# Kernel optimization log

Measured on AMD Instinct MI355X. Metric: run time of the kernel, lower is better.

## Reference

```python
"""Hybrid streaming encoder trunk (YOCO-style dual path), one inference step for two request groups.

Layers 0..N_A-1 (mixer A): macaron half-step SwiGLU -> multi-scale causal pooling mixer -> macaron half-step SwiGLU.
Layers N_A..DEPTH-1 (mixer B): macaron half-step SwiGLU -> multi-head latent attention reading ONE shared
compressed latent / decoupled rotary key computed from the stream after the last A layer -> macaron half-step SwiGLU.
All token mixing is chunk-causal with CHUNK = 64.

Inputs:
  x_prompt    (BATCH, SEQ, D_MODEL)         first SEQ frames of BATCH new streams (positions 0..SEQ-1)
  x_sample    (DEC_BATCH, DEC_SEQ, D_MODEL) next frames of DEC_BATCH running streams (positions PAST_LEN..)
  state_pool  (N_A, DEC_BATCH, POOL_STATE, D_MODEL) last 15 normed pooling-mixer input rows per A layer
  cache_ckv   (DEC_BATCH, PAST_LEN, KV_LORA)   shared MLA compressed latent rows of the cached frames
  cache_krope (DEC_BATCH, PAST_LEN, QK_ROPE)   shared MLA decoupled rotary key rows (normed, rotated)
  followed by the weights.
Output tuple:
  (y_prompt (BATCH, SEQ, D_MODEL),
   y_sample (DEC_BATCH, DEC_SEQ, D_MODEL),
   new_pool_prompt (N_A, BATCH, POOL_STATE, D_MODEL),
   new_pool_sample (N_A, DEC_BATCH, POOL_STATE, D_MODEL),
   new_ckv_prompt (BATCH, SEQ, KV_LORA),
   new_krope_prompt (BATCH, SEQ, QK_ROPE),
   new_ckv_sample (DEC_BATCH, DEC_SEQ, KV_LORA),
   new_krope_sample (DEC_BATCH, DEC_SEQ, QK_ROPE))
"""
import jax, jax.numpy as jnp
from jax import lax

D_MODEL = 1024
BATCH = 32
SEQ = 2048
DEPTH = 4
DEC_BATCH = 8
DEC_SEQ = 32
PAST_LEN = 1024

CHUNK = 64
N_A = DEPTH // 2
N_B = DEPTH - N_A
POOL_WINDOWS = (2, 4, 8, 16)
N_POOL_GROUPS = len(POOL_WINDOWS)
POOL_GROUP = D_MODEL // N_POOL_GROUPS
POOL_STATE = max(POOL_WINDOWS) - 1
N_HEADS = D_MODEL // 128
QK_NOPE = 128
QK_ROPE = 64
V_HEAD = 128
KV_LORA = D_MODEL // 4
Q_LORA = 3 * D_MODEL // 8
D_FF = ((8 * D_MODEL // 3 + 127) // 128) * 128
ROPE_BASE = 10000.0
Q_BLOCK = 128
EPS = 1e-6
ATTN_SCALE = (QK_NOPE + QK_ROPE) ** -0.5


def rms_norm(x, g):
    xf = x.astype(jnp.float32)
    y = xf * lax.rsqrt(jnp.mean(xf * xf, axis=-1, keepdims=True) + EPS)
    return (y * g.astype(jnp.float32)).astype(x.dtype)


def swiglu(h, w_in, w_out):
    gate, up = jnp.split(h @ w_in, 2, axis=-1)
    return (jax.nn.silu(gate) * up) @ w_out


def rope(x, pos):
    half = x.shape[-1] // 2
    inv = ROPE_BASE ** (-(jnp.arange(0, x.shape[-1], 2, dtype=jnp.float32) / x.shape[-1]))
    ang = pos.astype(jnp.float32)[:, None] * inv[None, :]
    cos = jnp.cos(ang)[None, :, None, :]
    sin = jnp.sin(ang)[None, :, None, :]
    xf = x.astype(jnp.float32)
    x1, x2 = xf[..., :half], xf[..., half:]
    return jnp.concatenate([x1 * cos - x2 * sin, x2 * cos + x1 * sin], axis=-1).astype(x.dtype)


def pool_mix(h, prev, start, w_pool, scale):
    B, S, _ = h.shape
    ext = jnp.concatenate([prev.astype(h.dtype), h], axis=1)
    pos_ext = start - POOL_STATE + jnp.arange(POOL_STATE + S)
    extf = jnp.where((pos_ext >= 0)[None, :, None], ext.astype(jnp.float32), 0.0)
    cs = jnp.concatenate([jnp.zeros((B, 1, D_MODEL), jnp.float32), jnp.cumsum(extf, axis=1)], axis=1)
    pos = start + jnp.arange(S)
    end = cs[:, POOL_STATE + 1:]
    hf = h.astype(jnp.float32)
    diffs = []
    for g, w in enumerate(POOL_WINDOWS):
        lo, hi = g * POOL_GROUP, (g + 1) * POOL_GROUP
        begin = cs[:, POOL_STATE + 1 - w:POOL_STATE + 1 - w + S, lo:hi]
        cnt = jnp.minimum(pos + 1, w).astype(jnp.float32)[None, :, None]
        diffs.append((end[..., lo:hi] - begin) / cnt - hf[..., lo:hi])
    d = jnp.stack(diffs, axis=2).astype(h.dtype)
    out = jnp.einsum('bsgc,gcd->bsgd', d, w_pool).reshape(B, S, D_MODEL)
    return out * scale, ext[:, -POOL_STATE:]


def mla_shared_latent(x, pos, kv_norm, w_dkv, c_norm, w_kr, kr_norm):
    h = rms_norm(x, kv_norm)
    c = rms_norm(h @ w_dkv, c_norm)
    kr = rope(rms_norm(h @ w_kr, kr_norm)[:, :, None, :], pos)[:, :, 0]
    return c, kr


def mla_shared_kv(c_all, w_uk, kn_norm, w_uv):
    B, T, _ = c_all.shape
    k_nope = rms_norm((c_all @ w_uk).reshape(B, T, N_HEADS, QK_NOPE), kn_norm)
    v = (c_all @ w_uv).reshape(B, T, N_HEADS, V_HEAD)
    return k_nope, v


def mla_attend(h, pos, start, P, k_nope, k_rope, v, w_dq, q_lat_norm, w_uq, qn_norm, qr_norm, w_o):
    B, S, _ = h.shape
    q_lat = rms_norm(h @ w_dq, q_lat_norm)
    q = (q_lat @ w_uq).reshape(B, S, N_HEADS, QK_NOPE + QK_ROPE)
    q_nope = rms_norm(q[..., :QK_NOPE], qn_norm)
    q_rope = rope(rms_norm(q[..., QK_NOPE:], qr_norm), pos)
    outs = []
    for qb in range(-(-S // Q_BLOCK)):
        q0 = qb * Q_BLOCK
        q1 = min(S, q0 + Q_BLOCK)
        nk = P + q1
        s = (jnp.einsum('bqhd,bkhd->bhqk', q_nope[:, q0:q1], k_nope[:, :nk], preferred_element_type=jnp.float32)
             + jnp.einsum('bqhr,bkr->bhqk', q_rope[:, q0:q1], k_rope[:, :nk], preferred_element_type=jnp.float32)) * ATTN_SCALE
        qc = (start + jnp.arange(q0, q1)) // CHUNK
        kc = (start - P + jnp.arange(nk)) // CHUNK
        s = jnp.where((kc[None, :] <= qc[:, None])[None, None], s, -jnp.inf)
        p = jax.nn.softmax(s, axis=-1)
        outs.append(jnp.einsum('bhqk,bkhd->bqhd', p.astype(v.dtype), v[:, :nk]))
    o = jnp.concatenate(outs, axis=1).reshape(B, S, N_HEADS * V_HEAD)
    return o @ w_o


def trunk(x, pool_prev, ckv_past, kr_past, start,
          ffn1_norm, ffn1_w_in, ffn1_w_out, mix_norm, ffn2_norm, ffn2_w_in, ffn2_w_out,
          pool_w, pool_scale, kv_norm, w_dkv, c_norm, w_kr, kr_norm, w_uk, kn_norm, w_uv,
          w_dq, q_lat_norm, w_uq, qn_norm, qr_norm, w_o):
    B, S, _ = x.shape
    P = ckv_past.shape[1]
    pos = start + jnp.arange(S, dtype=jnp.int32)
    new_pool = []
    c_new = kr_new = k_nope = k_rope = v = None
    for layer in range(DEPTH):
        if layer == N_A:
            c_new, kr_new = mla_shared_latent(x, pos, kv_norm, w_dkv, c_norm, w_kr, kr_norm)
            c_all = jnp.concatenate([ckv_past.astype(c_new.dtype), c_new], axis=1)
            k_rope = jnp.concatenate([kr_past.astype(kr_new.dtype), kr_new], axis=1)
            k_nope, v = mla_shared_kv(c_all, w_uk, kn_norm, w_uv)
        x = x + 0.5 * swiglu(rms_norm(x, ffn1_norm[layer]), ffn1_w_in[layer], ffn1_w_out[layer])
        h = rms_norm(x, mix_norm[layer])
        if layer < N_A:
            m, st = pool_mix(h, pool_prev[layer], start, pool_w[layer], pool_scale[layer])
            new_pool.append(st)
        else:
            i = layer - N_A
            m = mla_attend(h, pos, start, P, k_nope, k_rope, v, w_dq[i], q_lat_norm[i], w_uq[i],
                           qn_norm[i], qr_norm[i], w_o[i])
        x = x + m
        x = x + 0.5 * swiglu(rms_norm(x, ffn2_norm[layer]), ffn2_w_in[layer], ffn2_w_out[layer])
    return x, jnp.stack(new_pool, axis=0), c_new, kr_new


def setup_inputs(seed: int = 0) -> dict:
    key = jax.random.key(seed)
    ks = jax.random.split(key, 40)
    f32 = jnp.float32
    nrm = lambda k, shape, s: jax.random.normal(k, shape, f32) * s
    gain = lambda k, shape: 1.0 + 0.01 * jax.random.normal(k, shape, f32)
    HQ = N_HEADS * (QK_NOPE + QK_ROPE)
    return {
        'x_prompt': nrm(ks[0], (BATCH, SEQ, D_MODEL), 1.0),
        'x_sample': nrm(ks[1], (DEC_BATCH, DEC_SEQ, D_MODEL), 1.0),
        'state_pool': nrm(ks[2], (N_A, DEC_BATCH, POOL_STATE, D_MODEL), 1.0),
        'cache_ckv': nrm(ks[3], (DEC_BATCH, PAST_LEN, KV_LORA), 1.0),
        'cache_krope': nrm(ks[4], (DEC_BATCH, PAST_LEN, QK_ROPE), 1.0),
        'ffn1_norm': gain(ks[5], (DEPTH, D_MODEL)),
        'ffn1_w_in': nrm(ks[6], (DEPTH, D_MODEL, 2 * D_FF), D_MODEL ** -0.5),
        'ffn1_w_out': nrm(ks[7], (DEPTH, D_FF, D_MODEL), D_FF ** -0.5),
        'mix_norm': gain(ks[8], (DEPTH, D_MODEL)),
        'ffn2_norm': gain(ks[9], (DEPTH, D_MODEL)),
        'ffn2_w_in': nrm(ks[10], (DEPTH, D_MODEL, 2 * D_FF), D_MODEL ** -0.5),
        'ffn2_w_out': nrm(ks[11], (DEPTH, D_FF, D_MODEL), D_FF ** -0.5),
        'pool_w': nrm(ks[12], (N_A, N_POOL_GROUPS, POOL_GROUP, POOL_GROUP), POOL_GROUP ** -0.5),
        'pool_scale': 0.5 + 0.05 * jax.random.normal(ks[13], (N_A, D_MODEL), f32),
        'kv_norm': gain(ks[14], (D_MODEL,)),
        'w_dkv': nrm(ks[15], (D_MODEL, KV_LORA), D_MODEL ** -0.5),
        'c_norm': gain(ks[16], (KV_LORA,)),
        'w_kr': nrm(ks[17], (D_MODEL, QK_ROPE), D_MODEL ** -0.5),
        'kr_norm': gain(ks[18], (QK_ROPE,)),
        'w_uk': nrm(ks[19], (KV_LORA, N_HEADS * QK_NOPE), KV_LORA ** -0.5),
        'kn_norm': gain(ks[20], (QK_NOPE,)),
        'w_uv': nrm(ks[21], (KV_LORA, N_HEADS * V_HEAD), KV_LORA ** -0.5),
        'w_dq': nrm(ks[22], (N_B, D_MODEL, Q_LORA), D_MODEL ** -0.5),
        'q_lat_norm': gain(ks[23], (N_B, Q_LORA)),
        'w_uq': nrm(ks[24], (N_B, Q_LORA, HQ), Q_LORA ** -0.5),
        'qn_norm': gain(ks[25], (N_B, QK_NOPE)),
        'qr_norm': gain(ks[26], (N_B, QK_ROPE)),
        'w_o': nrm(ks[27], (N_B, N_HEADS * V_HEAD, D_MODEL), (N_HEADS * V_HEAD) ** -0.5),
    }


def reference(x_prompt, x_sample, state_pool, cache_ckv, cache_krope,
              ffn1_norm, ffn1_w_in, ffn1_w_out, mix_norm, ffn2_norm, ffn2_w_in, ffn2_w_out,
              pool_w, pool_scale, kv_norm, w_dkv, c_norm, w_kr, kr_norm, w_uk, kn_norm, w_uv,
              w_dq, q_lat_norm, w_uq, qn_norm, qr_norm, w_o):
    Bp = x_prompt.shape[0]
    pool_prev_p = jnp.zeros((N_A, Bp, POOL_STATE, D_MODEL), x_prompt.dtype)
    ckv_prev_p = jnp.zeros((Bp, 0, KV_LORA), x_prompt.dtype)
    kr_prev_p = jnp.zeros((Bp, 0, QK_ROPE), x_prompt.dtype)
    y_prompt, new_pool_prompt, new_ckv_prompt, new_krope_prompt = trunk(
        x_prompt, pool_prev_p, ckv_prev_p, kr_prev_p, 0,
        ffn1_norm, ffn1_w_in, ffn1_w_out, mix_norm, ffn2_norm, ffn2_w_in, ffn2_w_out,
        pool_w, pool_scale, kv_norm, w_dkv, c_norm, w_kr, kr_norm, w_uk, kn_norm, w_uv,
        w_dq, q_lat_norm, w_uq, qn_norm, qr_norm, w_o)
    y_sample, new_pool_sample, new_ckv_sample, new_krope_sample = trunk(
        x_sample, state_pool, cache_ckv, cache_krope, cache_ckv.shape[1],
        ffn1_norm, ffn1_w_in, ffn1_w_out, mix_norm, ffn2_norm, ffn2_w_in, ffn2_w_out,
        pool_w, pool_scale, kv_norm, w_dkv, c_norm, w_kr, kr_norm, w_uk, kn_norm, w_uv,
        w_dq, q_lat_norm, w_uq, qn_norm, qr_norm, w_o)
    return (y_prompt, y_sample, new_pool_prompt, new_pool_sample,
            new_ckv_prompt, new_krope_prompt, new_ckv_sample, new_krope_sample)
```

## Files before the change

### kernel.hip

```cpp
#include <hip/hip_runtime.h>
#include <hip/hip_cooperative_groups.h>
#include <cstdio>
#include <cstdint>
namespace cg = cooperative_groups;

#define LAS __attribute__((address_space(3)))
typedef unsigned short bf16_t;
typedef short bf16x8 __attribute__((ext_vector_type(8)));
typedef float f32x4 __attribute__((ext_vector_type(4)));
typedef float f32x2 __attribute__((ext_vector_type(2)));
typedef float f32x16 __attribute__((ext_vector_type(16)));
typedef unsigned u32x4 __attribute__((ext_vector_type(4)));
typedef unsigned u32x2 __attribute__((ext_vector_type(2)));

constexpr int DM = 1024, FF = 2816, TP = 65536, TS = 256, T = TP + TS, SEQ = 2048, NBATCH = 32, DBATCH = 8, DSEQ = 32, PAST = 1024;
constexpr int SKEY = 1088;
constexpr int TALL = TP + DBATCH * SKEY;
constexpr int KVL = 256, QL = 384, HQ = 1536, NH = 8, LATW = 320;
constexpr float EPS = 1e-6f;
constexpr int NTHREADS = 512;
constexpr int LDS_BYTES = 131072 + 1024;

constexpr size_t OUT_Y = 0;
constexpr size_t OUT_POOL_P = (size_t)T * DM;
constexpr size_t OUT_POOL_S = OUT_POOL_P + (size_t)2 * 32 * 15 * 1024;
constexpr size_t OUT_CKV_P = OUT_POOL_S + (size_t)2 * 8 * 15 * 1024;
constexpr size_t OUT_KR_P = OUT_CKV_P + (size_t)TP * 256;
constexpr size_t OUT_CKV_S = OUT_KR_P + (size_t)TP * 64;
constexpr size_t OUT_KR_S = OUT_CKV_S + (size_t)TS * 256;

constexpr size_t SZ_WIN = (size_t)5632 * 1024 * 2, SZ_WOUT = (size_t)1024 * 2816 * 2;
constexpr size_t WS_WIN = 0;
constexpr size_t WS_WOUT = WS_WIN + 8 * SZ_WIN;
constexpr size_t WS_WPOOL = WS_WOUT + 8 * SZ_WOUT;
constexpr size_t WS_WDKV = WS_WPOOL + (size_t)2 * 1024 * 256 * 2;
constexpr size_t WS_WUK = WS_WDKV + (size_t)512 * 1024 * 2;
constexpr size_t WS_WUV = WS_WUK + (size_t)1024 * 256 * 2;
constexpr size_t WS_WDQ = WS_WUV + (size_t)1024 * 256 * 2;
constexpr size_t WS_WUQ = WS_WDQ + (size_t)2 * 512 * 1024 * 2;
// ... 304 lines not shown
        const int gt = c * NTHREADS + tid, NGT = G * NTHREADS;
        const u32x4 z = (u32x4){0u, 0u, 0u, 0u};
        u32x4* d0 = (u32x4*)((bf16_t*)(ws + WS_WDKV) + (size_t)320 * 1024);
        for (int i = gt; i < 192 * 1024 / 8; i += NGT) d0[i] = z;
        for (int q = 0; q < 2; ++q) { u32x4* d1 = (u32x4*)((bf16_t*)(ws + WS_WDQ) + (size_t)q * 512 * 1024 + (size_t)384 * 1024);
            for (int i = gt; i < 128 * 1024 / 8; i += NGT) d1[i] = z; }
        float* ct = (float*)(ws + WS_ROPE); float* st = ct + 2048 * 32;
        for (int i = gt; i < 2048 * 32; i += NGT) {
            const int pos = i >> 5, j = i & 31;
            const float inv = exp2f(-(float)j * 0.41524101186092029f);
            const float rev = (float)pos * inv * 0.15915494309189535f;
            const float fr = rev - floorf(rev);
            ct[i] = __builtin_amdgcn_cosf(fr); st[i] = __builtin_amdgcn_sinf(fr);
        }
    }
    {
        bf16_t* xb = (bf16_t*)(ws + WS_XB); float* ssq = (float*)(ws + WS_SSQ);
        for (int row = gw; row < T; row += NGW) {
            const float* xr = (row < TP) ? p.in[0] + (size_t)row * DM : p.in[1] + (size_t)(row - TP) * DM;
            float s = 0.f;
#pragma unroll
            for (int j = 0; j < 4; ++j) {
                const f32x4 v = *(const f32x4*)(xr + 4 * lane + 256 * j);
                s += (v[0] * v[0] + v[1] * v[1]) + (v[2] * v[2] + v[3] * v[3]);
                u32x2 w; w.x = cvt_pk_bf16(v[0], v[1]); w.y = cvt_pk_bf16(v[2], v[3]);
                *(u32x2*)(xb + (size_t)row * DM + 4 * lane + 256 * j) = w;
            }
            s = wave_sum(s);
            if (lane < 16) ssq[(size_t)lane * T + row] = (lane == 0) ? s : 0.f;
        }
    }
}

__device__ __forceinline__ void pool_prep(const Params& p, int layer, const float* ssq, LAS unsigned char* lds, int G, int c) {
    int tid = threadIdx.x; asm volatile("" : "+v"(tid));
    LAS float* lrs = (LAS float*)lds;
    const float* x = p.out;
    const float* gain = p.in[8] + layer * DM;
    bf16_t* Dp = (bf16_t*)(p.ws + WS_D);
    const int col = 2 * tid, grp = tid >> 7, w = 2 << grp;
    const f32x2 g2 = *(const f32x2*)(gain + col);
    for (int item = c; item < 2048 + 8; item += G) {
        const bool samp = item >= 2048;
        int b, s0, S, rowbase, start;
        if (!samp) { b = item >> 6; s0 = (item & 63) * 32; rowbase = b * SEQ; S = SEQ; start = 0; }
        else { b = item - 2048; s0 = 0; rowbase = TP + b * DSEQ; S = DSEQ; start = PAST; }
        if (tid < 47) {
            const int s = s0 - 15 + tid; float r = 0.f;
            if (s >= 0) { const int row = rowbase + s; float sum = 0.f;
#pragma unroll
                for (int j = 0; j < 16; ++j) sum += ssq[(size_t)j * T + row];
                r = fast_rsqrt(sum * (1.0f / 1024.0f) + EPS); }
            lrs[tid] = r;
        }
        __syncthreads();
        const float* prev = p.in[2] + ((size_t)(layer * DBATCH + b) * 15) * DM;
        auto hrow = [&](int s) -> f32x2 {
            if (s >= 0) { const f32x2 v = *(const f32x2*)(x + (size_t)(rowbase + s) * DM + col); const float r = lrs[s - s0 + 15]; return (f32x2){v.x * r * g2.x, v.y * r * g2.y}; }
            if (samp) return *(const f32x2*)(prev + (size_t)(15 + s) * DM + col);
            return (f32x2){0.f, 0.f};
        };
        f32x2 sum = (f32x2){0.f, 0.f};
        for (int j = 1; j < w; ++j) { const f32x2 h = hrow(s0 - j); sum += h; }
        float* opool = samp ? p.out + OUT_POOL_S + ((size_t)(layer * DBATCH + b) * 15) * DM : p.out + OUT_POOL_P + ((size_t)(layer * NBATCH + b) * 15) * DM;
        for (int s = s0; s < s0 + 32; ++s) {
            const f32x2 hs = hrow(s); sum += hs;
            const int pos = start + s; const int cnt = (pos + 1 < w) ? pos + 1 : w;
            const float ic = 1.0f / (float)cnt;
            const f32x2 d = (f32x2){sum.x * ic - hs.x, sum.y * ic - hs.y};
            *(unsigned*)(Dp + ((size_t)grp * T + rowbase + s) * 256 + (col & 255)) = cvt_pk_bf16(d.x, d.y);
            if (s >= S - 15) *(f32x2*)(opool + (size_t)(s - (S - 15)) * DM + col) = hs;
            const f32x2 ho = hrow(s - w + 1); sum -= ho;
        }
        __syncthreads();
    }
}

__device__ __forceinline__ void latent_norm(const Params& p, int G, int c) {
    int tid = threadIdx.x; asm volatile("" : "+v"(tid));
    const int lane = tid & 63, wave = tid >> 6;
    const int gw = c * 8 + wave, NGW = G * 8;
    const float* raw = (const float*)(p.ws + WS_LATRAW);
    bf16_t* call = (bf16_t*)(p.ws + WS_CALL); bf16_t* krb = (bf16_t*)(p.ws + WS_KR);
    const float* ct = (const float*)(p.ws + WS_ROPE); const float* st = ct + 2048 * 32;
    const f32x4 cg4 = *(const f32x4*)(p.in[16] + 4 * lane);
    const float kg = p.in[18][lane];
    for (int row = gw; row < T; row += NGW) {
        const float* rr = raw + (size_t)row * LATW;
        const f32x4 v = *(const f32x4*)(rr + 4 * lane);
        const float kv = rr[256 + lane];
        const float sc = wave_sum((v[0] * v[0] + v[1] * v[1]) + (v[2] * v[2] + v[3] * v[3]));
        const float sk = wave_sum(kv * kv);
        const float rc = fast_rsqrt(sc * (1.0f / 256.0f) + EPS), rk = fast_rsqrt(sk * (1.0f / 64.0f) + EPS);
        const f32x4 cv = (f32x4){v[0] * rc * cg4[0], v[1] * rc * cg4[1], v[2] * rc * cg4[2], v[3] * rc * cg4[3]};
        const float kn = kv * rk * kg;
        int pos, krow; float* oc; float* ok;
        if (row < TP) { pos = row & (SEQ - 1); krow = row; oc = p.out + OUT_CKV_P + (size_t)row * 256; ok = p.out + OUT_KR_P + (size_t)row * 64; }
        else { const int r2 = row - TP, b = r2 >> 5, s = r2 & 31; pos = PAST + s; krow = TP + b * SKEY + PAST + s; oc = p.out + OUT_CKV_S + (size_t)r2 * 256; ok = p.out + OUT_KR_S + (size_t)r2 * 64; }
        const float other = __shfl_xor(kn, 32);
        const float cs = ct[pos * 32 + (lane & 31)], sn = st[pos * 32 + (lane & 31)];
        const float ko = (lane < 32) ? (kn * cs - other * sn) : (kn * cs + other * sn);
        *(f32x4*)(oc + 4 * lane) = cv;
        ok[lane] = ko;
        u32x2 w; w.x = cvt_pk_bf16(cv[0], cv[1]); w.y = cvt_pk_bf16(cv[2], cv[3]);
        *(u32x2*)(call + (size_t)krow * 256 + 4 * lane) = w;
        const float kon = __shfl_down(ko, 1);
        if ((lane & 1) == 0) *(unsigned*)(krb + (size_t)krow * 64 + lane) = cvt_pk_bf16(ko, kon);
    }
    for (int r = gw; r < DBATCH * SKEY; r += NGW) {
        const int b = r / SKEY, t = r % SKEY; const int krow = TP + r;
        if (t >= PAST && t < PAST + DSEQ) continue;
        u32x2 w = (u32x2){0u, 0u}; unsigned kw = 0u;
        if (t < PAST) {
            const f32x4 v = *(const f32x4*)(p.in[3] + ((size_t)b * PAST + t) * 256 + 4 * lane);
            w.x = cvt_pk_bf16(v[0], v[1]); w.y = cvt_pk_bf16(v[2], v[3]);
            if (lane < 32) { const f32x2 k2 = *(const f32x2*)(p.in[4] + ((size_t)b * PAST + t) * 64 + 2 * lane); kw = cvt_pk_bf16(k2.x, k2.y); }
        }
        *(u32x2*)(call + (size_t)krow * 256 + 4 * lane) = w;
        if (lane < 32) *(unsigned*)(krb + (size_t)krow * 64 + 2 * lane) = kw;
    }
}

__device__ __forceinline__ void k_assemble(const Params& p, int G, int c) {
    int tid = threadIdx.x; asm volatile("" : "+v"(tid));
    const int lane = tid & 63, wave = tid >> 6;
    const int gw = c * 8 + wave, NGW = G * 8;
    bf16_t* kn = (bf16_t*)(p.ws + WS_KN);
    const float* g = p.in[20] + (lane & 7) * 16;
    float gg[16];
#pragma unroll
    for (int i = 0; i < 16; ++i) gg[i] = g[i];
    for (int row = gw; row < TALL; row += NGW) {
        u32x4* ptr = (u32x4*)(kn + (size_t)row * 1024 + lane * 16);
        const u32x4 a = ptr[0], b = ptr[1];
        float v[16];
        v[0] = bflo(a.x); v[1] = bfhi(a.x); v[2] = bflo(a.y); v[3] = bfhi(a.y); v[4] = bflo(a.z); v[5] = bfhi(a.z); v[6] = bflo(a.w); v[7] = bfhi(a.w);
        v[8] = bflo(b.x); v[9] = bfhi(b.x); v[10] = bflo(b.y); v[11] = bfhi(b.y); v[12] = bflo(b.z); v[13] = bfhi(b.z); v[14] = bflo(b.w); v[15] = bfhi(b.w);
        float s = 0.f;
#pragma unroll
        for (int i = 0; i < 16; ++i) s += v[i] * v[i];
        s += __shfl_xor(s, 1); s += __shfl_xor(s, 2); s += __shfl_xor(s, 4);
        const float r = fast_rsqrt(s * (1.0f / 128.0f) + EPS);
        u32x4 oa, ob;
        oa.x = cvt_pk_bf16(v[0] * r * gg[0], v[1] * r * gg[1]); oa.y = cvt_pk_bf16(v[2] * r * gg[2], v[3] * r * gg[3]);
        oa.z = cvt_pk_bf16(v[4] * r * gg[4], v[5] * r * gg[5]); oa.w = cvt_pk_bf16(v[6] * r * gg[6], v[7] * r * gg[7]);
        ob.x = cvt_pk_bf16(v[8] * r * gg[8], v[9] * r * gg[9]); ob.y = cvt_pk_bf16(v[10] * r * gg[10], v[11] * r * gg[11]);
        ob.z = cvt_pk_bf16(v[12] * r * gg[12], v[13] * r * gg[13]); ob.w = cvt_pk_bf16(v[14] * r * gg[14], v[15] * r * gg[15]);
        ptr[0] = oa; ptr[1] = ob;
    }
}

__device__ __forceinline__ void qlat_norm(const Params& p, int G, int c) {
    int tid = threadIdx.x; asm volatile("" : "+v"(tid));
    const int lane = tid & 63, wave = tid >> 6;
    const int gw = c * 8 + wave, NGW = G * 8;
    const float* raw = (const float*)(p.ws + WS_DQRAW); bf16_t* ql = (bf16_t*)(p.ws + WS_QLAT);
    for (int row = gw; row < T; row += NGW) {
        const float* rr = raw + (size_t)row * QL;
        f32x2 v[3]; float s = 0.f;
#pragma unroll
        for (int j = 0; j < 3; ++j) { v[j] = *(const f32x2*)(rr + 2 * lane + 128 * j); s += v[j].x * v[j].x + v[j].y * v[j].y; }
        s = wave_sum(s);
        const float r = fast_rsqrt(s * (1.0f / 384.0f) + EPS);
#pragma unroll
        for (int j = 0; j < 3; ++j) *(unsigned*)(ql + (size_t)row * QL + 2 * lane + 128 * j) = cvt_pk_bf16(v[j].x * r, v[j].y * r);
    }
}

__device__ __forceinline__ void q_assemble(const Params& p, int i, int G, int c) {
    int tid = threadIdx.x; asm volatile("" : "+v"(tid));
    const int lane = tid & 63, wave = tid >> 6;
    const int gw = c * 8 + wave, NGW = G * 8;
    bf16_t* Q = (bf16_t*)(p.ws + WS_Q);
    const float* ct = (const float*)(p.ws + WS_ROPE); const float* st = ct + 2048 * 32;
    const int head = lane >> 3, sub = lane & 7;
    const float SC = 0.07216878364870323f * 1.4426950408889634f;
    float gn[16], gr[8];
#pragma unroll
    for (int j = 0; j < 16; ++j) gn[j] = p.in[25][i * 128 + sub * 16 + j] * SC;
#pragma unroll
    for (int j = 0; j < 8; ++j) gr[j] = p.in[26][i * 64 + sub * 8 + j];
    for (int row = gw; row < T; row += NGW) {
        const int pos = (row < TP) ? (row & (SEQ - 1)) : (PAST + ((row - TP) & 31));
        bf16_t* qh = Q + (size_t)row * HQ + head * 192;
        u32x4* pn = (u32x4*)(qh + sub * 16); u32x4* pr = (u32x4*)(qh + 128 + sub * 8);
        const u32x4 a = pn[0], b = pn[1], rw = pr[0];
        float v[16], rv[8];
        v[0] = bflo(a.x); v[1] = bfhi(a.x); v[2] = bflo(a.y); v[3] = bfhi(a.y); v[4] = bflo(a.z); v[5] = bfhi(a.z); v[6] = bflo(a.w); v[7] = bfhi(a.w);
        v[8] = bflo(b.x); v[9] = bfhi(b.x); v[10] = bflo(b.y); v[11] = bfhi(b.y); v[12] = bflo(b.z); v[13] = bfhi(b.z); v[14] = bflo(b.w); v[15] = bfhi(b.w);
        rv[0] = bflo(rw.x); rv[1] = bfhi(rw.x); rv[2] = bflo(rw.y); rv[3] = bfhi(rw.y); rv[4] = bflo(rw.z); rv[5] = bfhi(rw.z); rv[6] = bflo(rw.w); rv[7] = bfhi(rw.w);
        float s = 0.f, s2 = 0.f;
#pragma unroll
        for (int j = 0; j < 16; ++j) s += v[j] * v[j];
#pragma unroll
        for (int j = 0; j < 8; ++j) s2 += rv[j] * rv[j];
        s += __shfl_xor(s, 1); s += __shfl_xor(s, 2); s += __shfl_xor(s, 4);
        s2 += __shfl_xor(s2, 1); s2 += __shfl_xor(s2, 2); s2 += __shfl_xor(s2, 4);
        const float rn = fast_rsqrt(s * (1.0f / 128.0f) + EPS), rr = fast_rsqrt(s2 * (1.0f / 64.0f) + EPS);
        u32x4 oa, ob;
        oa.x = cvt_pk_bf16(v[0] * rn * gn[0], v[1] * rn * gn[1]); oa.y = cvt_pk_bf16(v[2] * rn * gn[2], v[3] * rn * gn[3]);
        oa.z = cvt_pk_bf16(v[4] * rn * gn[4], v[5] * rn * gn[5]); oa.w = cvt_pk_bf16(v[6] * rn * gn[6], v[7] * rn * gn[7]);
        ob.x = cvt_pk_bf16(v[8] * rn * gn[8], v[9] * rn * gn[9]); ob.y = cvt_pk_bf16(v[10] * rn * gn[10], v[11] * rn * gn[11]);
        ob.z = cvt_pk_bf16(v[12] * rn * gn[12], v[13] * rn * gn[13]); ob.w = cvt_pk_bf16(v[14] * rn * gn[14], v[15] * rn * gn[15]);
        pn[0] = oa; pn[1] = ob;
        float o[8];
        const int jb = (sub & 3) * 8;
#pragma unroll
        for (int j = 0; j < 8; ++j) {
            const float me = rv[j] * rr * gr[j];
            const float other = __shfl_xor(me, 4);
            const float cs = ct[pos * 32 + jb + j], sn = st[pos * 32 + jb + j];
            o[j] = ((sub < 4) ? (me * cs - other * sn) : (me * cs + other * sn)) * SC;
        }
        u32x4 orr; orr.x = cvt_pk_bf16(o[0], o[1]); orr.y = cvt_pk_bf16(o[2], o[3]); orr.z = cvt_pk_bf16(o[4], o[5]); orr.w = cvt_pk_bf16(o[6], o[7]);
        pr[0] = orr;
    }
}

#define MFMA32(a, b, c) __builtin_amdgcn_mfma_f32_32x32x16_bf16((a), (b), (c), 0, 0, 0)
constexpr int KSTR = 400, VSTR = 144, KBUF = 64 * KSTR, VBUF = 128 * VSTR, ABUF = KBUF + VBUF;
__device__ __forceinline__ void attn_phase(const Params& p, LAS unsigned char* lds, int G, int c) {
    int tid = threadIdx.x; asm volatile("" : "+v"(tid));
    const int wid = __builtin_amdgcn_readfirstlane(tid >> 6), lane = tid & 63, l32 = lane & 31, hi = lane >> 5;
    const bf16_t* Q = (const bf16_t*)(p.ws + WS_Q); const bf16_t* KN = (const bf16_t*)(p.ws + WS_KN); const bf16_t* KR = (const bf16_t*)(p.ws + WS_KR);
    const bf16_t* VT = (const bf16_t*)(p.ws + WS_VT); bf16_t* O = (bf16_t*)(p.ws + WS_O);
    for (int idx = c; idx < 2048 + 64; idx += G) {
        int h, qrow0, krow0, ntiles, wave_last; bool partial;
        if (idx < 2048) { const int bh = idx & 255, r = idx >> 8, qblk = (r & 1) ? (r >> 1) : 7 - (r >> 1), b = bh >> 3; h = bh & 7;
            qrow0 = b * SEQ + qblk * 256; krow0 = b * SEQ; ntiles = 4 * qblk + 4; wave_last = 4 * qblk + (wid >> 1); partial = false; }
        else { const int s = idx - 2048, b = s >> 3; h = s & 7; qrow0 = TP + b * DSEQ; krow0 = TP + b * SKEY; ntiles = 17; wave_last = (wid == 0) ? 16 : -1; partial = true; }
        const bool active = wave_last >= 0;
        bf16x8 qf[12];
        if (active) {
            const bf16_t* qp = Q + (size_t)(qrow0 + wid * 32 + l32) * HQ + h * 192 + hi * 8;
#pragma unroll
            for (int kk = 0; kk < 12; ++kk) qf[kk] = *(const bf16x8*)(qp + kk * 16);
        } else {
#pragma unroll
            for (int kk = 0; kk < 12; ++kk) qf[kk] = (bf16x8){0, 0, 0, 0, 0, 0, 0, 0};
        }
        f32x16 o[4];
#pragma unroll
        for (int d = 0; d < 4; ++d)
#pragma unroll
            for (int r = 0; r < 16; ++r) o[d][r] = 0.f;
        float mrun = -INFINITY, lsum = 0.f;
        const int kp0 = tid, kp1 = tid + 512;
        const int rk = tid >> 3, rc = tid & 7;
// ... 69 lines not shown
                    }
            }
            if (t + 1 < ntiles) ATT_WRITE(lds + ((t + 1) & 1) * ABUF);
            __syncthreads();
        }
        if (active) {
            const float l = lsum + __shfl_xor(lsum, 32);
            const float inv = 1.0f / l;
            bf16_t* op = O + (size_t)(qrow0 + wid * 32 + l32) * DM + h * 128 + 4 * hi;
#pragma unroll
            for (int d = 0; d < 4; ++d)
#pragma unroll
                for (int g4 = 0; g4 < 4; ++g4) {
                    u32x2 w; w.x = cvt_pk_bf16(o[d][4 * g4] * inv, o[d][4 * g4 + 1] * inv); w.y = cvt_pk_bf16(o[d][4 * g4 + 2] * inv, o[d][4 * g4 + 3] * inv);
                    *(u32x2*)(op + d * 32 + 8 * g4) = w;
                }
        }
#undef ATT_LOAD
#undef ATT_WRITE
    }
}

__global__ void __launch_bounds__(NTHREADS, 2) yoco_fwd(Params p) {
    extern __shared__ __attribute__((aligned(16))) unsigned char lds_raw[];
    LAS unsigned char* lds = (LAS unsigned char*)lds_raw;
    cg::grid_group grid = cg::this_grid();
    const int G = gridDim.x, c = blockIdx.x;
    unsigned char* ws = p.ws;
    bf16_t* xb = (bf16_t*)(ws + WS_XB); bf16_t* Hb = (bf16_t*)(ws + WS_H);
    float* ssqb = (float*)(ws + WS_SSQ);
    float* xo = p.out;
    int cur = 0;

#ifndef NO_P0
    phase0(p, lds, G, c);
#endif
    grid.sync();

    for (int l = 0; l < 4; ++l) {
        for (int hf = 0; hf < 2; ++hf) {
            if (hf == 1) {
                if (l < 2) {
#ifndef NO_PP
                    pool_prep(p, l, ssqb + (size_t)cur * 16 * T, lds, G, c);
#endif
                    grid.sync();
                    {
                        pg8::Gemm g{(const bf16_t*)(ws + WS_D), (const bf16_t*)(ws + WS_WPOOL) + (size_t)l * 1024 * 256, 256, 256, 256, T / 256, 4, (size_t)T * 256 * 2};
                        pg8::StaticOrder S; S.init(T / 256, 4, G, c);
                        pg8::EpiResid E{xo, xo + (size_t)TP * DM, xo, xb, ssqb + (size_t)(cur ^ 1) * 16 * T, p.in[13] + l * DM, 1.0f};
#ifndef NO_EPIRESID
                        pg8::gemm_phase<pg8::EpiResid>(lds, g, S, E);
#endif
                    }
                    cur ^= 1;
                    grid.sync();
                } else {
                    const int i = l - 2;
                    {
                        pg8::Gemm g{xb, (const bf16_t*)(ws + WS_WDQ) + (size_t)i * 512 * 1024, 1024, 1024, 1024, T / 256, 2, 0};
                        pg8::StaticOrder S; S.init(T / 256, 2, G, c);
                        pg8::EpiRawF32 E{(float*)(ws + WS_DQRAW), QL, QL, ssqb + (size_t)cur * 16 * T};
#ifndef NO_EPIRAWF32
                        pg8::gemm_phase<pg8::EpiRawF32>(lds, g, S, E);
#endif
                    }
                    grid.sync();
#ifndef NO_EW
                    qlat_norm(p, G, c);
#endif
                    grid.sync();
                    {
                        pg8::Gemm g{(const bf16_t*)(ws + WS_QLAT), (const bf16_t*)(ws + WS_WUQ) + (size_t)i * 1536 * 384, 384, 384, 384, T / 256, 6, 0};
                        pg8::StaticOrder S; S.init(T / 256, 6, G, c);
                        pg8::EpiRawBf16 E{(bf16_t*)(ws + WS_Q), HQ};
#ifndef NO_EPIRAWBF16
                        pg8::gemm_phase<pg8::EpiRawBf16>(lds, g, S, E);
#endif
                    }
                    grid.sync();
#ifndef NO_QA
                    q_assemble(p, i, G, c);
#endif
                    grid.sync();
#ifndef NO_ATT
                    attn_phase(p, lds, G, c);
#endif
                    grid.sync();
                    {
                        pg8::Gemm g{(const bf16_t*)(ws + WS_O), (const bf16_t*)(ws + WS_WO) + (size_t)i * 1024 * 1024, 1024, 1024, 1024, T / 256, 4, 0};
                        pg8::StaticOrder S; S.init(T / 256, 4, G, c);
                        pg8::EpiResid E{xo, xo + (size_t)TP * DM, xo, xb, ssqb + (size_t)(cur ^ 1) * 16 * T, nullptr, 1.0f};
#ifndef NO_EPIRESID
                        pg8::gemm_phase<pg8::EpiResid>(lds, g, S, E);
#endif
                    }
                    cur ^= 1;
                    grid.sync();
                }
            }
            {
                pg8::Gemm g{xb, (const bf16_t*)(ws + WS_WIN + (size_t)(2 * l + hf) * SZ_WIN), 1024, 1024, 1024, T / 256, 22, 0};
                pg8::StaticOrder S; S.init(T / 256, 22, G, c);
                pg8::EpiSwiglu E{Hb, ssqb + (size_t)cur * 16 * T};
#ifndef NO_EPISWIGLU
                pg8::gemm_phase<pg8::EpiSwiglu>(lds, g, S, E);
#endif
            }
            grid.sync();
            {
                pg8::Gemm g{Hb, (const bf16_t*)(ws + WS_WOUT + (size_t)(2 * l + hf) * SZ_WOUT), FF, FF, FF, T / 256, 4, 0};
                pg8::StaticOrder S; S.init(T / 256, 4, G, c);
                const bool first = (l == 0 && hf == 0);
                pg8::EpiResid E{first ? p.in[0] : xo, first ? p.in[1] : xo + (size_t)TP * DM, xo, xb, ssqb + (size_t)(cur ^ 1) * 16 * T, nullptr, 0.5f};
#ifndef NO_EPIRESID
                pg8::gemm_phase<pg8::EpiResid>(lds, g, S, E);
#endif
            }
            cur ^= 1;
            grid.sync();
        }
        if (l == 1) {
            {
                pg8::Gemm g{xb, (const bf16_t*)(ws + WS_WDKV), 1024, 1024, 1024, T / 256, 2, 0};
                pg8::StaticOrder S; S.init(T / 256, 2, G, c);
                pg8::EpiRawF32 E{(float*)(ws + WS_LATRAW), LATW, LATW, ssqb + (size_t)cur * 16 * T};
#ifndef NO_EPIRAWF32
                pg8::gemm_phase<pg8::EpiRawF32>(lds, g, S, E);
#endif
            }
            grid.sync();
#ifndef NO_EW
            latent_norm(p, G, c);
#endif
            grid.sync();
            {
                pg8::Gemm g{(const bf16_t*)(ws + WS_CALL), (const bf16_t*)(ws + WS_WUK), 256, 256, 256, TALL / 256, 4, 0};
                pg8::StaticOrder S; S.init(TALL / 256, 4, G, c);
                pg8::EpiRawBf16 E{(bf16_t*)(ws + WS_KN), 1024};
#ifndef NO_EPIRAWBF16
// ... 41 lines not shown
```

Before: 14.62 ms.

## Specialize pooling window per group, batch rows in norm phases, add phase-repeat probes

Pooling prep is rewritten as a template per window size. It loads all rows needed for a 32-row item into registers up front, instead of reloading each row twice through a lambda with a runtime window. The k_assemble, qlat_norm and q_assemble loops now handle 4 or 2 rows per wave iteration, so more loads are in flight at once; q_assemble also reads cos/sin as vectors. DUP_* macros are added that can repeat phase0, attention and the FFN-in GEMM for timing experiments. They default to 1, which drops the old NO_* disable switches, and the register-heavy pooling arrays may add pressure.

```diff
diff --git a/kernel.hip b/kernel.hip
--- a/kernel.hip
+++ b/kernel.hip
@@ -5,6 +5,15 @@
 namespace cg = cooperative_groups;
 
 #define LAS __attribute__((address_space(3)))
+#ifndef DUP_FFNIN
+#define DUP_FFNIN 1
+#endif
+#ifndef DUP_ATT
+#define DUP_ATT 1
+#endif
+#ifndef DUP_P0
+#define DUP_P0 1
+#endif
 typedef unsigned short bf16_t;
 typedef short bf16x8 __attribute__((ext_vector_type(8)));
 typedef float f32x4 __attribute__((ext_vector_type(4)));
@@ -375,13 +384,46 @@
     }
 }
 
+template <int W>
+__device__ __forceinline__ void pool_item(const float* x, const float* prev, bool samp, int rowbase, int s0, int S, int start, int col, int grp, f32x2 g2,
+                                          const LAS float* lrs, bf16_t* Dp, float* opool) {
+    f32x2 h[31 + W];
+#pragma unroll
+    for (int j = -(W - 1); j < 32; ++j) {
+        const int s = s0 + j;
+        const float* src = (s >= 0) ? x + (size_t)(rowbase + s) * DM + col : (samp ? prev + (size_t)(15 + s) * DM + col : x + (size_t)rowbase * DM + col);
+        h[j + W - 1] = *(const f32x2*)src;
+    }
+#pragma unroll
+    for (int j = -(W - 1); j < 32; ++j) {
+        const int s = s0 + j;
+        f32x2 sc;
+        if (s >= 0) { const float r = lrs[j + 15]; sc = (f32x2){r * g2.x, r * g2.y}; }
+        else sc = samp ? (f32x2){1.f, 1.f} : (f32x2){0.f, 0.f};
+        h[j + W - 1] = h[j + W - 1] * sc;
+    }
+    f32x2 sum = (f32x2){0.f, 0.f};
+#pragma unroll
+    for (int j = 0; j < W - 1; ++j) sum += h[j];
+#pragma unroll
+    for (int j = 0; j < 32; ++j) {
+        const int s = s0 + j;
+        const f32x2 hs = h[j + W - 1]; sum += hs;
+        const int pos = start + s; const int cnt = (pos + 1 < W) ? pos + 1 : W;
+        const float ic = 1.0f / (float)cnt;
+        const f32x2 d = (f32x2){sum.x * ic - hs.x, sum.y * ic - hs.y};
+        *(unsigned*)(Dp + ((size_t)grp * T + rowbase + s) * 256 + (col & 255)) = cvt_pk_bf16(d.x, d.y);
+        if (s >= S - 15) *(f32x2*)(opool + (size_t)(s - (S - 15)) * DM + col) = hs;
+        sum -= h[j];
+    }
+}
 __device__ __forceinline__ void pool_prep(const Params& p, int layer, const float* ssq, LAS unsigned char* lds, int G, int c) {
     int tid = threadIdx.x; asm volatile("" : "+v"(tid));
     LAS float* lrs = (LAS float*)lds;
     const float* x = p.out;
     const float* gain = p.in[8] + layer * DM;
     bf16_t* Dp = (bf16_t*)(p.ws + WS_D);
-    const int col = 2 * tid, grp = tid >> 7, w = 2 << grp;
+    const int col = 2 * tid, grp = __builtin_amdgcn_readfirstlane(tid >> 7);
     const f32x2 g2 = *(const f32x2*)(gain + col);
     for (int item = c; item < 2048 + 8; item += G) {
         const bool samp = item >= 2048;
@@ -398,23 +440,11 @@
         }
         __syncthreads();
         const float* prev = p.in[2] + ((size_t)(layer * DBATCH + b) * 15) * DM;
-        auto hrow = [&](int s) -> f32x2 {
-            if (s >= 0) { const f32x2 v = *(const f32x2*)(x + (size_t)(rowbase + s) * DM + col); const float r = lrs[s - s0 + 15]; return (f32x2){v.x * r * g2.x, v.y * r * g2.y}; }
-            if (samp) return *(const f32x2*)(prev + (size_t)(15 + s) * DM + col);
-            return (f32x2){0.f, 0.f};
-        };
-        f32x2 sum = (f32x2){0.f, 0.f};
-        for (int j = 1; j < w; ++j) { const f32x2 h = hrow(s0 - j); sum += h; }
         float* opool = samp ? p.out + OUT_POOL_S + ((size_t)(layer * DBATCH + b) * 15) * DM : p.out + OUT_POOL_P + ((size_t)(layer * NBATCH + b) * 15) * DM;
-        for (int s = s0; s < s0 + 32; ++s) {
-            const f32x2 hs = hrow(s); sum += hs;
-            const int pos = start + s; const int cnt = (pos + 1 < w) ? pos + 1 : w;
-            const float ic = 1.0f / (float)cnt;
-            const f32x2 d = (f32x2){sum.x * ic - hs.x, sum.y * ic - hs.y};
-            *(unsigned*)(Dp + ((size_t)grp * T + rowbase + s) * 256 + (col & 255)) = cvt_pk_bf16(d.x, d.y);
-            if (s >= S - 15) *(f32x2*)(opool + (size_t)(s - (S - 15)) * DM + col) = hs;
-            const f32x2 ho = hrow(s - w + 1); sum -= ho;
-        }
+        if (grp == 0) pool_item<2>(x, prev, samp, rowbase, s0, S, start, col, grp, g2, lrs, Dp, opool);
+        else if (grp == 1) pool_item<4>(x, prev, samp, rowbase, s0, S, start, col, grp, g2, lrs, Dp, opool);
+        else if (grp == 2) pool_item<8>(x, prev, samp, rowbase, s0, S, start, col, grp, g2, lrs, Dp, opool);
+        else pool_item<16>(x, prev, samp, rowbase, s0, S, start, col, grp, g2, lrs, Dp, opool);
         __syncthreads();
     }
 }
@@ -464,6 +494,10 @@
     }
 }
 
+__device__ __forceinline__ void unpack16(const u32x4 a, const u32x4 b, float (&v)[16]) {
+    v[0] = bflo(a.x); v[1] = bfhi(a.x); v[2] = bflo(a.y); v[3] = bfhi(a.y); v[4] = bflo(a.z); v[5] = bfhi(a.z); v[6] = bflo(a.w); v[7] = bfhi(a.w);
+    v[8] = bflo(b.x); v[9] = bfhi(b.x); v[10] = bflo(b.y); v[11] = bfhi(b.y); v[12] = bflo(b.z); v[13] = bfhi(b.z); v[14] = bflo(b.w); v[15] = bfhi(b.w);
+}
 __device__ __forceinline__ void k_assemble(const Params& p, int G, int c) {
     int tid = threadIdx.x; asm volatile("" : "+v"(tid));
     const int lane = tid & 63, wave = tid >> 6;
@@ -473,23 +507,26 @@
     float gg[16];
 #pragma unroll
     for (int i = 0; i < 16; ++i) gg[i] = g[i];
-    for (int row = gw; row < TALL; row += NGW) {
-        u32x4* ptr = (u32x4*)(kn + (size_t)row * 1024 + lane * 16);
-        const u32x4 a = ptr[0], b = ptr[1];
-        float v[16];
-        v[0] = bflo(a.x); v[1] = bfhi(a.x); v[2] = bflo(a.y); v[3] = bfhi(a.y); v[4] = bflo(a.z); v[5] = bfhi(a.z); v[6] = bflo(a.w); v[7] = bfhi(a.w);
-        v[8] = bflo(b.x); v[9] = bfhi(b.x); v[10] = bflo(b.y); v[11] = bfhi(b.y); v[12] = bflo(b.z); v[13] = bfhi(b.z); v[14] = bflo(b.w); v[15] = bfhi(b.w);
-        float s = 0.f;
-#pragma unroll
-        for (int i = 0; i < 16; ++i) s += v[i] * v[i];
-        s += __shfl_xor(s, 1); s += __shfl_xor(s, 2); s += __shfl_xor(s, 4);
-        const float r = fast_rsqrt(s * (1.0f / 128.0f) + EPS);
-        u32x4 oa, ob;
-        oa.x = cvt_pk_bf16(v[0] * r * gg[0], v[1] * r * gg[1]); oa.y = cvt_pk_bf16(v[2] * r * gg[2], v[3] * r * gg[3]);
-        oa.z = cvt_pk_bf16(v[4] * r * gg[4], v[5] * r * gg[5]); oa.w = cvt_pk_bf16(v[6] * r * gg[6], v[7] * r * gg[7]);
-        ob.x = cvt_pk_bf16(v[8] * r * gg[8], v[9] * r * gg[9]); ob.y = cvt_pk_bf16(v[10] * r * gg[10], v[11] * r * gg[11]);
-        ob.z = cvt_pk_bf16(v[12] * r * gg[12], v[13] * r * gg[13]); ob.w = cvt_pk_bf16(v[14] * r * gg[14], v[15] * r * gg[15]);
-        ptr[0] = oa; ptr[1] = ob;
+    for (int row0 = gw * 4; row0 < TALL; row0 += NGW * 4) {
+        u32x4 a[4], b[4];
+#pragma unroll
+        for (int q = 0; q < 4; ++q) { const u32x4* ptr = (const u32x4*)(kn + (size_t)(row0 + q) * 1024 + lane * 16); a[q] = ptr[0]; b[q] = ptr[1]; }
+#pragma unroll
+        for (int q = 0; q < 4; ++q) {
+            float v[16]; unpack16(a[q], b[q], v);
+            float s = 0.f;
+#pragma unroll
+            for (int i = 0; i < 16; ++i) s += v[i] * v[i];
+            s += __shfl_xor(s, 1); s += __shfl_xor(s, 2); s += __shfl_xor(s, 4);
+            const float r = fast_rsqrt(s * (1.0f / 128.0f) + EPS);
+            u32x4 oa, ob;
+            oa.x = cvt_pk_bf16(v[0] * r * gg[0], v[1] * r * gg[1]); oa.y = cvt_pk_bf16(v[2] * r * gg[2], v[3] * r * gg[3]);
+            oa.z = cvt_pk_bf16(v[4] * r * gg[4], v[5] * r * gg[5]); oa.w = cvt_pk_bf16(v[6] * r * gg[6], v[7] * r * gg[7]);
+            ob.x = cvt_pk_bf16(v[8] * r * gg[8], v[9] * r * gg[9]); ob.y = cvt_pk_bf16(v[10] * r * gg[10], v[11] * r * gg[11]);
+            ob.z = cvt_pk_bf16(v[12] * r * gg[12], v[13] * r * gg[13]); ob.w = cvt_pk_bf16(v[14] * r * gg[14], v[15] * r * gg[15]);
+            u32x4* ptr = (u32x4*)(kn + (size_t)(row0 + q) * 1024 + lane * 16);
+            ptr[0] = oa; ptr[1] = ob;
+        }
     }
 }
 
@@ -498,15 +535,22 @@
     const int lane = tid & 63, wave = tid >> 6;
     const int gw = c * 8 + wave, NGW = G * 8;
     const float* raw = (const float*)(p.ws + WS_DQRAW); bf16_t* ql = (bf16_t*)(p.ws + WS_QLAT);
-    for (int row = gw; row < T; row += NGW) {
-        const float* rr = raw + (size_t)row * QL;
-        f32x2 v[3]; float s = 0.f;
-#pragma unroll
-        for (int j = 0; j < 3; ++j) { v[j] = *(const f32x2*)(rr + 2 * lane + 128 * j); s += v[j].x * v[j].x + v[j].y * v[j].y; }
-        s = wave_sum(s);
-        const float r = fast_rsqrt(s * (1.0f / 384.0f) + EPS);
-#pragma unroll
-        for (int j = 0; j < 3; ++j) *(unsigned*)(ql + (size_t)row * QL + 2 * lane + 128 * j) = cvt_pk_bf16(v[j].x * r, v[j].y * r);
+    for (int row0 = gw * 4; row0 < T; row0 += NGW * 4) {
+        f32x2 v[4][3];
+#pragma unroll
+        for (int q = 0; q < 4; ++q)
+#pragma unroll
+            for (int j = 0; j < 3; ++j) v[q][j] = *(const f32x2*)(raw + (size_t)(row0 + q) * QL + 2 * lane + 128 * j);
+#pragma unroll
+        for (int q = 0; q < 4; ++q) {
+            float s = 0.f;
+#pragma unroll
+            for (int j = 0; j < 3; ++j) s += v[q][j].x * v[q][j].x + v[q][j].y * v[q][j].y;
+            s = wave_sum(s);
+            const float r = fast_rsqrt(s * (1.0f / 384.0f) + EPS);
+#pragma unroll
+            for (int j = 0; j < 3; ++j) *(unsigned*)(ql + (size_t)(row0 + q) * QL + 2 * lane + 128 * j) = cvt_pk_bf16(v[q][j].x * r, v[q][j].y * r);
+        }
     }
 }
 
@@ -523,40 +567,52 @@
     for (int j = 0; j < 16; ++j) gn[j] = p.in[25][i * 128 + sub * 16 + j] * SC;
 #pragma unroll
     for (int j = 0; j < 8; ++j) gr[j] = p.in[26][i * 64 + sub * 8 + j];
-    for (int row = gw; row < T; row += NGW) {
-        const int pos = (row < TP) ? (row & (SEQ - 1)) : (PAST + ((row - TP) & 31));
-        bf16_t* qh = Q + (size_t)row * HQ + head * 192;
-        u32x4* pn = (u32x4*)(qh + sub * 16); u32x4* pr = (u32x4*)(qh + 128 + sub * 8);
-        const u32x4 a = pn[0], b = pn[1], rw = pr[0];
-        float v[16], rv[8];
-        v[0] = bflo(a.x); v[1] = bfhi(a.x); v[2] = bflo(a.y); v[3] = bfhi(a.y); v[4] = bflo(a.z); v[5] = bfhi(a.z); v[6] = bflo(a.w); v[7] = bfhi(a.w);
-        v[8] = bflo(b.x); v[9] = bfhi(b.x); v[10] = bflo(b.y); v[11] = bfhi(b.y); v[12] = bflo(b.z); v[13] = bfhi(b.z); v[14] = bflo(b.w); v[15] = bfhi(b.w);
-        rv[0] = bflo(rw.x); rv[1] = bfhi(rw.x); rv[2] = bflo(rw.y); rv[3] = bfhi(rw.y); rv[4] = bflo(rw.z); rv[5] = bfhi(rw.z); rv[6] = bflo(rw.w); rv[7] = bfhi(rw.w);
-        float s = 0.f, s2 = 0.f;
-#pragma unroll
-        for (int j = 0; j < 16; ++j) s += v[j] * v[j];
-#pragma unroll
-        for (int j = 0; j < 8; ++j) s2 += rv[j] * rv[j];
-        s += __shfl_xor(s, 1); s += __shfl_xor(s, 2); s += __shfl_xor(s, 4);
-        s2 += __shfl_xor(s2, 1); s2 += __shfl_xor(s2, 2); s2 += __shfl_xor(s2, 4);
-        const float rn = fast_rsqrt(s * (1.0f / 128.0f) + EPS), rr = fast_rsqrt(s2 * (1.0f / 64.0f) + EPS);
-        u32x4 oa, ob;
-        oa.x = cvt_pk_bf16(v[0] * rn * gn[0], v[1] * rn * gn[1]); oa.y = cvt_pk_bf16(v[2] * rn * gn[2], v[3] * rn * gn[3]);
-        oa.z = cvt_pk_bf16(v[4] * rn * gn[4], v[5] * rn * gn[5]); oa.w = cvt_pk_bf16(v[6] * rn * gn[6], v[7] * rn * gn[7]);
-        ob.x = cvt_pk_bf16(v[8] * rn * gn[8], v[9] * rn * gn[9]); ob.y = cvt_pk_bf16(v[10] * rn * gn[10], v[11] * rn * gn[11]);
-        ob.z = cvt_pk_bf16(v[12] * rn * gn[12], v[13] * rn * gn[13]); ob.w = cvt_pk_bf16(v[14] * rn * gn[14], v[15] * rn * gn[15]);
-        pn[0] = oa; pn[1] = ob;
-        float o[8];
-        const int jb = (sub & 3) * 8;
-#pragma unroll
-        for (int j = 0; j < 8; ++j) {
-            const float me = rv[j] * rr * gr[j];
-            const float other = __shfl_xor(me, 4);
-            const float cs = ct[pos * 32 + jb + j], sn = st[pos * 32 + jb + j];
-            o[j] = ((sub < 4) ? (me * cs - other * sn) : (me * cs + other * sn)) * SC;
-        }
-        u32x4 orr; orr.x = cvt_pk_bf16(o[0], o[1]); orr.y = cvt_pk_bf16(o[2], o[3]); orr.z = cvt_pk_bf16(o[4], o[5]); orr.w = cvt_pk_bf16(o[6], o[7]);
-        pr[0] = orr;
+    const int jb = (sub & 3) * 8;
+    for (int row0 = gw * 2; row0 < T; row0 += NGW * 2) {
+        u32x4 a[2], b[2], rw[2]; f32x4 c0[2], c1[2], n0[2], n1[2];
+#pragma unroll
+        for (int q = 0; q < 2; ++q) {
+            const int row = row0 + q;
+            const int pos = (row < TP) ? (row & (SEQ - 1)) : (PAST + ((row - TP) & 31));
+            const bf16_t* qh = Q + (size_t)row * HQ + head * 192;
+            const u32x4* pn = (const u32x4*)(qh + sub * 16); const u32x4* pr = (const u32x4*)(qh + 128 + sub * 8);
+            a[q] = pn[0]; b[q] = pn[1]; rw[q] = pr[0];
+            c0[q] = *(const f32x4*)(ct + pos * 32 + jb); c1[q] = *(const f32x4*)(ct + pos * 32 + jb + 4);
+            n0[q] = *(const f32x4*)(st + pos * 32 + jb); n1[q] = *(const f32x4*)(st + pos * 32 + jb + 4);
+        }
+#pragma unroll
+        for (int q = 0; q < 2; ++q) {
+            const int row = row0 + q;
+            bf16_t* qh = Q + (size_t)row * HQ + head * 192;
+            u32x4* pn = (u32x4*)(qh + sub * 16); u32x4* pr = (u32x4*)(qh + 128 + sub * 8);
+            float v[16], rv[8];
+            unpack16(a[q], b[q], v);
+            rv[0] = bflo(rw[q].x); rv[1] = bfhi(rw[q].x); rv[2] = bflo(rw[q].y); rv[3] = bfhi(rw[q].y); rv[4] = bflo(rw[q].z); rv[5] = bfhi(rw[q].z); rv[6] = bflo(rw[q].w); rv[7] = bfhi(rw[q].w);
+            float s = 0.f, s2 = 0.f;
+#pragma unroll
+            for (int j = 0; j < 16; ++j) s += v[j] * v[j];
+#pragma unroll
+            for (int j = 0; j < 8; ++j) s2 += rv[j] * rv[j];
+            s += __shfl_xor(s, 1); s += __shfl_xor(s, 2); s += __shfl_xor(s, 4);
+            s2 += __shfl_xor(s2, 1); s2 += __shfl_xor(s2, 2); s2 += __shfl_xor(s2, 4);
+            const float rn = fast_rsqrt(s * (1.0f / 128.0f) + EPS), rr = fast_rsqrt(s2 * (1.0f / 64.0f) + EPS);
+            u32x4 oa, ob;
+            oa.x = cvt_pk_bf16(v[0] * rn * gn[0], v[1] * rn * gn[1]); oa.y = cvt_pk_bf16(v[2] * rn * gn[2], v[3] * rn * gn[3]);
+            oa.z = cvt_pk_bf16(v[4] * rn * gn[4], v[5] * rn * gn[5]); oa.w = cvt_pk_bf16(v[6] * rn * gn[6], v[7] * rn * gn[7]);
+            ob.x = cvt_pk_bf16(v[8] * rn * gn[8], v[9] * rn * gn[9]); ob.y = cvt_pk_bf16(v[10] * rn * gn[10], v[11] * rn * gn[11]);
+            ob.z = cvt_pk_bf16(v[12] * rn * gn[12], v[13] * rn * gn[13]); ob.w = cvt_pk_bf16(v[14] * rn * gn[14], v[15] * rn * gn[15]);
+            pn[0] = oa; pn[1] = ob;
+            float o[8];
+#pragma unroll
+            for (int j = 0; j < 8; ++j) {
+                const float me = rv[j] * rr * gr[j];
+                const float other = __shfl_xor(me, 4);
+                const float cs = (j < 4) ? c0[q][j & 3] : c1[q][j & 3], sn = (j < 4) ? n0[q][j & 3] : n1[q][j & 3];
+                o[j] = ((sub < 4) ? (me * cs - other * sn) : (me * cs + other * sn)) * SC;
+            }
+            u32x4 orr; orr.x = cvt_pk_bf16(o[0], o[1]); orr.y = cvt_pk_bf16(o[2], o[3]); orr.z = cvt_pk_bf16(o[4], o[5]); orr.w = cvt_pk_bf16(o[6], o[7]);
+            pr[0] = orr;
+        }
     }
 }
 
@@ -692,9 +748,7 @@
     float* xo = p.out;
     int cur = 0;
 
-#ifndef NO_P0
-    phase0(p, lds, G, c);
-#endif
+    for (int rep = 0; rep < DUP_P0; ++rep) { phase0(p, lds, G, c); if (rep + 1 < DUP_P0) __syncthreads(); }
     grid.sync();
 
     for (int l = 0; l < 4; ++l) {
@@ -743,9 +797,7 @@
                     q_assemble(p, i, G, c);
 #endif
                     grid.sync();
-#ifndef NO_ATT
-                    attn_phase(p, lds, G, c);
-#endif
+                    for (int rep = 0; rep < DUP_ATT; ++rep) attn_phase(p, lds, G, c);
                     grid.sync();
                     {
                         pg8::Gemm g{(const bf16_t*)(ws + WS_O), (const bf16_t*)(ws + WS_WO) + (size_t)i * 1024 * 1024, 1024, 1024, 1024, T / 256, 4, 0};
@@ -763,9 +815,7 @@
                 pg8::Gemm g{xb, (const bf16_t*)(ws + WS_WIN + (size_t)(2 * l + hf) * SZ_WIN), 1024, 1024, 1024, T / 256, 22, 0};
                 pg8::StaticOrder S; S.init(T / 256, 22, G, c);
                 pg8::EpiSwiglu E{Hb, ssqb + (size_t)cur * 16 * T};
-#ifndef NO_EPISWIGLU
-                pg8::gemm_phase<pg8::EpiSwiglu>(lds, g, S, E);
-#endif
+                for (int rep = 0; rep < DUP_FFNIN; ++rep) pg8::gemm_phase<pg8::EpiSwiglu>(lds, g, S, E);
             }
             grid.sync();
             {
```

After: 14.21 ms. -2.8%, faster.
